# Kernel optimization log

Hardware: AMD Instinct MI355X
Metric: run time of the kernel (lower is better)

The kernel has to match this reference:

```python
"""Hybrid chunk-causal streaming encoder trunk (DEPTH layers) with parallel gated token mixers.

Each layer:
  xn = RMSNorm(x)
  [aq|ak|av|mq|mk|mv|mo|i|f|ga|gm] = xn @ w_in   (single combined input projection)
  A = chunked band attention (own chunk + 8 previous chunks) with learned per-head
      clipped relative-position bias                      -> (B, S, 512)
  M = mLSTM matrix memory (exp input gate, sigmoid forget gate, running-max stabiliser),
      chunkwise-parallel form, causal short conv on q/k, headwise RMSNorm, sigmoid output gate
                                                          -> (B, S, 512)
  y = sigmoid(ga) * (A @ w_att_proj) + sigmoid(gm) * (M @ w_mlstm_proj)
  x = x + y @ w_out
  x = x + relu(RMSNorm(x) @ w_up)^2 @ w_down
Final RMSNorm.
Input x: (BATCH, SEQ, D_MODEL) float32; output: (BATCH, SEQ, D_MODEL).
"""
import math
import jax, jax.numpy as jnp
from jax import lax

D_MODEL = 1024
BATCH = 4
SEQ = 4096
DEPTH = 2

CHUNK = 64
NORM_EPS = 1e-6
ATT_HEADS = 8
ATT_HEAD_DIM = 64
ATT_WIDTH = ATT_HEADS * ATT_HEAD_DIM
LEFT_CHUNKS = 8
BAND_CHUNKS = LEFT_CHUNKS + 1
MAX_REL_DIST = 256
N_REL = 2 * MAX_REL_DIST + 1
MLSTM_HEADS = 4
MLSTM_HEAD_DIM = 128
MLSTM_WIDTH = MLSTM_HEADS * MLSTM_HEAD_DIM
CONV_WIDTH = 4
D_FF = 4 * D_MODEL
IN_SIZES = (ATT_WIDTH, ATT_WIDTH, ATT_WIDTH,
            MLSTM_WIDTH, MLSTM_WIDTH, MLSTM_WIDTH, MLSTM_WIDTH,
            MLSTM_HEADS, MLSTM_HEADS,
            D_MODEL, D_MODEL)
D_IN = 3 * ATT_WIDTH + 4 * MLSTM_WIDTH + 2 * MLSTM_HEADS + 2 * D_MODEL


def rms_norm(x, g):
    xf = x.astype(jnp.float32)
    y = xf * lax.rsqrt(jnp.mean(xf * xf, axis=-1, keepdims=True) + NORM_EPS)
    return (y * g.astype(jnp.float32)).astype(x.dtype)


def causal_depthwise_conv(x, w, bias):
    c = x.shape[-1]
    out = lax.conv_general_dilated(
        x, w[:, None, :].astype(x.dtype), window_strides=(1,),
        padding=[(CONV_WIDTH - 1, 0)], dimension_numbers=('NWC', 'WIO', 'NWC'),
        feature_group_count=c)
    return out + bias.astype(x.dtype)


def chunk_band_attention(q, k, v, rel_bias):
    b, s, h, d = q.shape
    nc = s // CHUNK
    f32 = jnp.float32
    qc = q.astype(f32).reshape(b, nc, CHUNK, h, d)
    pad = ((0, 0), (LEFT_CHUNKS, 0), (0, 0), (0, 0), (0, 0))
    kp = jnp.pad(k.astype(f32).reshape(b, nc, CHUNK, h, d), pad)
    vp = jnp.pad(v.astype(f32).reshape(b, nc, CHUNK, h, d), pad)
    kband = jnp.concatenate([kp[:, j:j + nc] for j in range(BAND_CHUNKS)], axis=2)
    vband = jnp.concatenate([vp[:, j:j + nc] for j in range(BAND_CHUNKS)], axis=2)
    scores = jnp.einsum('bclhd,bckhd->bchlk', qc, kband) * (1.0 / math.sqrt(d))
    t_idx = jnp.arange(CHUNK)[:, None]
    kb_idx = jnp.arange(BAND_CHUNKS * CHUNK)[None, :]
    rel = t_idx - kb_idx + LEFT_CHUNKS * CHUNK
    rel_idx = jnp.clip(rel, -MAX_REL_DIST, MAX_REL_DIST) + MAX_REL_DIST
    bias = rel_bias.astype(f32)[:, rel_idx]
    key_chunk = jnp.arange(nc)[:, None] - LEFT_CHUNKS + kb_idx // CHUNK
    valid = key_chunk >= 0
    scores = scores + bias[None, None]
    scores = jnp.where(valid[None, :, None, None, :], scores, -1e30)
    p = jax.nn.softmax(scores, axis=-1)
    out = jnp.einsum('bchlk,bckhd->bclhd', p, vband)
    return out.reshape(b, s, h * d).astype(q.dtype)


def mlstm_chunkwise(q, k, v, i_pre, f_pre):
    b, s, h, d = q.shape
    nc = s // CHUNK
    L = CHUNK
    f32 = jnp.float32
    q = q.astype(f32).reshape(b, nc, L, h, d)
    k = k.astype(f32).reshape(b, nc, L, h, d) * (1.0 / math.sqrt(d))
    v = v.astype(f32).reshape(b, nc, L, h, d)
    ig = i_pre.astype(f32).reshape(b, nc, L, h)
    logf = jax.nn.log_sigmoid(f_pre.astype(f32)).reshape(b, nc, L, h)
    bcum = jnp.cumsum(logf, axis=2)
    b_last = bcum[:, :, -1]
    a = b_last[:, :, None] - bcum + ig
    m_loc = jnp.max(a, axis=2)
    w = jnp.exp(a - m_loc[:, :, None])
    c_loc = jnp.einsum('bclh,bclhv,bclhk->bchvk', w, v, k)
    n_loc = jnp.einsum('bclh,bclhk->bchk', w, k)

    def step(carry, xs):
        c_prev, n_prev, m_prev = carry
        c_l, n_l, m_l, bl = xs
        m_new = jnp.maximum(bl + m_prev, m_l)
        s_prev = jnp.exp(bl + m_prev - m_new)
        s_loc = jnp.exp(m_l - m_new)
        c_new = s_prev[..., None, None] * c_prev + s_loc[..., None, None] * c_l
        n_new = s_prev[..., None] * n_prev + s_loc[..., None] * n_l
        return (c_new, n_new, m_new), (c_prev, n_prev, m_prev)

    init = (jnp.zeros((b, h, d, d), f32), jnp.zeros((b, h, d), f32), jnp.zeros((b, h), f32))
    xs = (jnp.moveaxis(c_loc, 1, 0), jnp.moveaxis(n_loc, 1, 0),
          jnp.moveaxis(m_loc, 1, 0), jnp.moveaxis(b_last, 1, 0))
    _, (c_st, n_st, m_st) = lax.scan(step, init, xs)
    c_st = jnp.moveaxis(c_st, 0, 1)
    n_st = jnp.moveaxis(n_st, 0, 1)
    m_st = jnp.moveaxis(m_st, 0, 1)

    g = bcum + m_st[:, :, None]
    dmat = bcum[:, :, :, None, :] - bcum[:, :, None, :, :] + ig[:, :, None, :, :]
    causal = jnp.tril(jnp.ones((L, L), dtype=bool))
    dmat = jnp.where(causal[None, None, :, :, None], dmat, -jnp.inf)
    m_t = jnp.maximum(g, jnp.max(dmat, axis=3))
    dw = jnp.exp(dmat - m_t[:, :, :, None, :])
    qk = jnp.einsum('bcthd,bcshd->bctsh', q, k) * dw
    inter = jnp.exp(g - m_t)
    num = (inter[..., None] * jnp.einsum('bchvk,bcthk->bcthv', c_st, q)
           + jnp.einsum('bctsh,bcshv->bcthv', qk, v))
    den = inter * jnp.einsum('bchk,bcthk->bcth', n_st, q) + jnp.sum(qk, axis=3)
    hout = num / jnp.maximum(jnp.abs(den), jnp.exp(-m_t))[..., None]
    return hout.reshape(b, s, h * d)


def hybrid_layer(x, mix_norm_g, w_in, conv_w, conv_b, b_igate, b_fgate, rel_bias,
                 mh_norm_g, w_att_proj, w_mlstm_proj, w_out, ffn_norm_g, w_up, w_down):
    bsz, s, _ = x.shape
    xn = rms_norm(x, mix_norm_g)
    proj = xn @ w_in
    points = []
    acc = 0
    for size in IN_SIZES[:-1]:
        acc += size
        points.append(acc)
    aq, ak, av, mq, mk, mv, mo, ipre, fpre, ga, gm = jnp.split(proj, points, axis=-1)

    att = chunk_band_attention(
        aq.reshape(bsz, s, ATT_HEADS, ATT_HEAD_DIM),
        ak.reshape(bsz, s, ATT_HEADS, ATT_HEAD_DIM),
        av.reshape(bsz, s, ATT_HEADS, ATT_HEAD_DIM), rel_bias)

    mqk = jax.nn.silu(causal_depthwise_conv(jnp.concatenate([mq, mk], axis=-1), conv_w, conv_b))
    mq_c, mk_c = jnp.split(mqk, [MLSTM_WIDTH], axis=-1)
    hm = mlstm_chunkwise(
        mq_c.reshape(bsz, s, MLSTM_HEADS, MLSTM_HEAD_DIM),
        mk_c.reshape(bsz, s, MLSTM_HEADS, MLSTM_HEAD_DIM),
        mv.reshape(bsz, s, MLSTM_HEADS, MLSTM_HEAD_DIM),
        ipre + b_igate, fpre + b_fgate)
    hm = rms_norm(hm.reshape(bsz, s, MLSTM_HEADS, MLSTM_HEAD_DIM),
                  mh_norm_g.reshape(MLSTM_HEADS, MLSTM_HEAD_DIM)).reshape(bsz, s, MLSTM_WIDTH)
    mlstm_out = (jax.nn.sigmoid(mo.astype(jnp.float32)) * hm).astype(x.dtype)

    y = jax.nn.sigmoid(ga) * (att @ w_att_proj) + jax.nn.sigmoid(gm) * (mlstm_out @ w_mlstm_proj)
    x = x + y @ w_out

    hn = rms_norm(x, ffn_norm_g)
    x = x + jnp.square(jax.nn.relu(hn @ w_up)) @ w_down
    return x


def setup_inputs(seed: int = 0) -> dict:
    key = jax.random.key(seed)
    ks = jax.random.split(key, 16)
    f32 = jnp.float32
    nrm = lambda k, shape, scale: jax.random.normal(k, shape, f32) * scale
    return {
        "x": nrm(ks[0], (BATCH, SEQ, D_MODEL), 1.0),
        "mix_norm_g": 1.0 + nrm(ks[1], (DEPTH, D_MODEL), 0.02),
        "w_in": nrm(ks[2], (DEPTH, D_MODEL, D_IN), D_MODEL ** -0.5),
        "conv_w": nrm(ks[3], (DEPTH, CONV_WIDTH, 2 * MLSTM_WIDTH), CONV_WIDTH ** -0.5),
        "conv_b": nrm(ks[4], (DEPTH, 2 * MLSTM_WIDTH), 0.01),
        "b_igate": nrm(ks[5], (DEPTH, MLSTM_HEADS), 0.1),
        "b_fgate": 3.0 + 3.0 * jax.random.uniform(ks[6], (DEPTH, MLSTM_HEADS), f32),
        "rel_bias": nrm(ks[7], (DEPTH, ATT_HEADS, N_REL), 0.2),
        "mh_norm_g": 1.0 + nrm(ks[8], (DEPTH, MLSTM_WIDTH), 0.02),
        "w_att_proj": nrm(ks[9], (DEPTH, ATT_WIDTH, D_MODEL), ATT_WIDTH ** -0.5),
        "w_mlstm_proj": nrm(ks[10], (DEPTH, MLSTM_WIDTH, D_MODEL), MLSTM_WIDTH ** -0.5),
        "w_out": nrm(ks[11], (DEPTH, D_MODEL, D_MODEL), D_MODEL ** -0.5),
        "ffn_norm_g": 1.0 + nrm(ks[12], (DEPTH, D_MODEL), 0.02),
        "w_up": nrm(ks[13], (DEPTH, D_MODEL, D_FF), D_MODEL ** -0.5),
        "w_down": nrm(ks[14], (DEPTH, D_FF, D_MODEL), D_FF ** -0.5),
        "final_norm_g": 1.0 + nrm(ks[15], (D_MODEL,), 0.02),
    }


def reference(x, mix_norm_g, w_in, conv_w, conv_b, b_igate, b_fgate, rel_bias, mh_norm_g,
              w_att_proj, w_mlstm_proj, w_out, ffn_norm_g, w_up, w_down, final_norm_g):
    for l in range(DEPTH):
        x = hybrid_layer(x, mix_norm_g[l], w_in[l], conv_w[l], conv_b[l], b_igate[l], b_fgate[l],
                         rel_bias[l], mh_norm_g[l], w_att_proj[l], w_mlstm_proj[l], w_out[l],
                         ffn_norm_g[l], w_up[l], w_down[l])
    return rms_norm(x, final_norm_g)
```

## Files before the change

### kernel.hip

```cpp
#include <hip/hip_runtime.h>
#include <cstdio>
#include <cstdint>

namespace pg8 {
#define PG8_LAS __attribute__((address_space(3)))
typedef unsigned short bf16_t;
typedef short bf16x8 __attribute__((ext_vector_type(8)));
typedef float f32x4 __attribute__((ext_vector_type(4)));
typedef unsigned u32x4 __attribute__((ext_vector_type(4)));
constexpr int BM = 256, BK = 64, HALF = 128, HTB = HALF * BK * 2  , STAGE_BYTES = 8 * HTB, NXCD = 8, WGM = 8;

__host__ __device__ __forceinline__ int lds_byte(int r, int c) { const int st = (r >> 4) * 2 + (c >> 5), rr = r & 15, cc = c & 31, ob = rr * 64 + cc * 2; return st * 1024 + (ob ^ (((ob >> 9) & 1) << 5)); }
__host__ __device__ __forceinline__ void stage_rc(int b, int& R, int& C) { const int st = b / 1024, sb = b % 1024, swz = sb ^ (((sb >> 9) & 1) << 5); R = (st >> 1) * 16 + swz / 64; C = (st & 1) * 32 + (swz % 64) / 2; }
__host__ __device__ __forceinline__ int perm32(int rho) { const int n = rho >> 4, i = rho & 15; return 8 * (i >> 2) + 4 * n + (i & 3); }

struct Unit { int pm, pn; };
struct Gemm { const bf16_t* A; const bf16_t* Bt; int M, N, K; };

struct StaticOrder {
    int nM, nN, nwg, G, c;
    __host__ __device__ void init(int M, int N, int G_, int c_) { nM = M / BM; nN = N / BM; nwg = nM * nN; G = G_; c = c_; }
    __host__ __device__ bool next(int i, Unit& u) const {
        const long L = (long)i * G + c; if (L >= nwg) return false;
        int wgid = (int)L; { const int q = nwg / NXCD, r = nwg % NXCD, xcd = wgid % NXCD, off = wgid / NXCD; wgid = (xcd < r ? xcd * (q + 1) : r * (q + 1) + (xcd - r) * q) + off; }
        const int nig = WGM * nN, gid = wgid / nig, fm = gid * WGM, gsz = (nM - fm) < WGM ? (nM - fm) : WGM;
        u.pm = fm + ((wgid % nig) % gsz); u.pn = (wgid % nig) / gsz; return true;
    }
    __device__ __forceinline__ void a_ready(const Unit&) const {}
    __device__ __forceinline__ void done(const Unit&) const {}
};

__device__ __forceinline__ unsigned cvt_pk_bf16(float lo, float hi) { unsigned r; asm volatile("v_cvt_pk_bf16_f32 %0, %1, %2" : "=v"(r) : "v"(lo), "v"(hi)); return r; }
__device__ __forceinline__ float bflo(unsigned w) { return __uint_as_float(w << 16); }
__device__ __forceinline__ float bfhi(unsigned w) { return __uint_as_float(w & 0xffff0000u); }
__device__ __forceinline__ float rstd_of(float ss) { return rsqrtf(ss * (1.0f / 1024.0f) + 1e-6f); }
__device__ __forceinline__ float sigm(float x) { return 1.0f / (1.0f + __expf(-x)); }
typedef unsigned u32x2 __attribute__((ext_vector_type(2)));

template <int mode> struct EpiAny {
    static constexpr bool PERM = true, AFTER_DRAIN = false;
    bf16_t* O; int ldc; const bf16_t* Z; const float* ssq_in; const float* base; float* outf; float* ssq_out; bf16_t* O2; int ldc2, split;
    __device__ __forceinline__ void operator()(const f32x4 (&acc)[2][2][4][2], const Unit& u, int wr, int wc, int fr, int fq) const {
        const int row0 = u.pm * BM + wr * 64 + fr, col0 = u.pn * BM + wc * 32 + 8 * fq;
        if (mode == 6) {
            float rs[2][8];
#pragma unroll
            for (int bj = 0; bj < 2; ++bj) { const f32x4 s0 = *(const f32x4*)(ssq_in + col0 + bj * HALF), s1 = *(const f32x4*)(ssq_in + col0 + bj * HALF + 4);
#pragma unroll
                for (int e = 0; e < 4; ++e) { rs[bj][e] = rstd_of(s0[e]); rs[bj][4 + e] = rstd_of(s1[e]); } }
#pragma unroll
            for (int ai = 0; ai < 2; ++ai)
#pragma unroll
                for (int m = 0; m < 4; ++m) {
                    const int row = row0 + ai * HALF + m * 16; bf16_t* rowp = O + (size_t)row * ldc + col0;
#pragma unroll
                    for (int bj = 0; bj < 2; ++bj) {
                        const f32x4 v0 = acc[ai][bj][m][0], v1 = acc[ai][bj][m][1];
                        u32x4 w; w.x = cvt_pk_bf16(v0[0] * rs[bj][0], v0[1] * rs[bj][1]); w.y = cvt_pk_bf16(v0[2] * rs[bj][2], v0[3] * rs[bj][3]);
                        w.z = cvt_pk_bf16(v1[0] * rs[bj][4], v1[1] * rs[bj][5]); w.w = cvt_pk_bf16(v1[2] * rs[bj][6], v1[3] * rs[bj][7]);
                        *(u32x4*)(rowp + bj * HALF) = w;
                    }
                }
        } else if (mode <= 1) {
            bf16_t* ob = O; int ld = ldc, cc = col0;
            if (mode == 0 && u.pn * BM >= split) { ob = O2; ld = ldc2; cc = col0 - split; }
#pragma unroll
            for (int ai = 0; ai < 2; ++ai)
#pragma unroll
                for (int m = 0; m < 4; ++m) {
                    const int row = row0 + ai * HALF + m * 16; const float rs = rstd_of(ssq_in[row]);
                    bf16_t* rowp = ob + (size_t)row * ld + cc;
#pragma unroll
                    for (int bj = 0; bj < 2; ++bj) {
                        f32x4 v0 = acc[ai][bj][m][0] * rs, v1 = acc[ai][bj][m][1] * rs;
                        if (mode == 1) {
#pragma unroll
                            for (int e = 0; e < 4; ++e) { const float a = fmaxf(v0[e], 0.f), b = fmaxf(v1[e], 0.f); v0[e] = a * a; v1[e] = b * b; }
                        }
                        u32x4 w; w.x = cvt_pk_bf16(v0[0], v0[1]); w.y = cvt_pk_bf16(v0[2], v0[3]); w.z = cvt_pk_bf16(v1[0], v1[1]); w.w = cvt_pk_bf16(v1[2], v1[3]);
                        *(u32x4*)(rowp + bj * HALF) = w;
                    }
                }
        } else if (mode == 2) {
#pragma unroll
            for (int ai = 0; ai < 2; ++ai)
#pragma unroll
                for (int m = 0; m < 4; ++m) {
                    const int row = row0 + ai * HALF + m * 16; bf16_t* rowp = O + (size_t)row * ldc + col0;
#pragma unroll
                    for (int bj = 0; bj < 2; ++bj) {
                        const f32x4 v0 = acc[ai][bj][m][0], v1 = acc[ai][bj][m][1];
                        u32x4 w; w.x = cvt_pk_bf16(v0[0], v0[1]); w.y = cvt_pk_bf16(v0[2], v0[3]); w.z = cvt_pk_bf16(v1[0], v1[1]); w.w = cvt_pk_bf16(v1[2], v1[3]);
                        *(u32x4*)(rowp + bj * HALF) = w;
                    }
                }
        } else if (mode <= 4) {
// ... 185 lines not shown
#define MK_ONE_LAUNCH 1
#endif

constexpr int M = 16384, DM = 1024, SEQ = 4096, NCHK = 64, CHK = 64, DFF = 4096, DIN_SRC = 5640;
constexpr int LD1 = 1024, LD2 = 1536, N2_MQ = 0, N2_MO = 512, N2_MK = 1024, T_MK = 0, T_AV = 512, T_MV = 1024;
constexpr int NUNIT = 1024;
constexpr float EPS = 1e-6f;

constexpr size_t MiB = 1u << 20;
constexpr size_t WS_CTL = 0, CTL_ZERO_BYTES = 1 * MiB;
constexpr size_t WS_SSQ = 1 * MiB;
constexpr size_t WS_WG = 1 * MiB + 320 * 1024;
constexpr size_t WS_GATES = 1 * MiB + 512 * 1024;
constexpr size_t WS_NLOC = 2 * MiB;
constexpr size_t WS_MLOC = 2 * MiB + 512 * 1024;
constexpr size_t WS_BLAST = WS_MLOC + 4096, WS_MST = WS_BLAST + 4096;
constexpr size_t WS_W = 3 * MiB;
constexpr size_t W_IN = 0, W_A = (size_t)5632 * 1024, W_M = W_A + 512 * 1024, W_O = W_M + 512 * 1024, W_UP = W_O + 1024 * 1024, W_DN = W_UP + (size_t)4096 * 1024, W_END = W_DN + (size_t)4096 * 1024;
static_assert(WS_W + W_END * 2 <= 34 * MiB, "weights");
constexpr size_t WS_XB = 34 * MiB;
constexpr size_t WS_N1 = 66 * MiB;
constexpr size_t WS_N2 = 98 * MiB;
constexpr size_t WS_T = 146 * MiB;
constexpr size_t WS_MOUT = 146 * MiB;
constexpr size_t WS_Y = 162 * MiB;
constexpr size_t WS_Z = 66 * MiB;
constexpr size_t WS_ATT = 194 * MiB;
constexpr size_t WS_CLOC = 210 * MiB;
constexpr size_t WS_H = 66 * MiB;
constexpr size_t WS_END = 242 * MiB;

constexpr int RING_BYTES = 131072, LDSCTL_OFF = RING_BYTES, MISC_OFF = LDSCTL_OFF + 320, LDS_BYTES = 147456;
constexpr int CW_BAR = 4096;

__device__ __forceinline__ unsigned f2bf(float f) { unsigned u = __builtin_bit_cast(unsigned, f); return (u + 0x7fffu + ((u >> 16) & 1u)) >> 16; }
__device__ __forceinline__ unsigned pk2(float lo, float hi) { return f2bf(lo) | (f2bf(hi) << 16); }
__device__ __forceinline__ float bf2f(bf16 v) { return __uint_as_float(((unsigned)v) << 16); }
__device__ __forceinline__ float blo(unsigned w) { return __uint_as_float(w << 16); }
__device__ __forceinline__ float bhi(unsigned w) { return __uint_as_float(w & 0xffff0000u); }
__device__ __forceinline__ float sigmf(float x) { return 1.0f / (1.0f + __expf(-x)); }
__device__ __forceinline__ float wave_sum(float v) {
#pragma unroll
    for (int o = 1; o < 64; o <<= 1) v += __shfl_xor(v, o);
    return v;
}

__device__ __forceinline__ int win_src_col(int n0) {
    if (n0 >= 3584) return n0 + 8;
    const int blk = n0 >> 9; const int st = blk == 0 ? 0 : blk == 1 ? 512 : blk == 2 ? 1536 : blk == 3 ? 3072 : blk == 4 ? 2048 : blk == 5 ? 1024 : 2560;
    return st + (n0 & 511);
}
__device__ __forceinline__ void transpose_item(const float* W, int ldw, int is_win, const float* g, bf16* WT, int K, int nblk, LAS float* scr, int item, int lane) {
    const int kb = item / nblk, nb = item % nblk, k0 = 64 * kb, n0 = 32 * nb, sc0 = is_win ? win_src_col(n0) : n0;
#pragma unroll 8
    for (int i = 0; i < 32; ++i) { const int kk = 2 * i + (lane >> 5); const float gv = g ? g[k0 + kk] : 1.0f; scr[kk * 33 + (lane & 31)] = W[(size_t)(k0 + kk) * ldw + sc0 + (lane & 31)] * gv; }
    LDS_WAIT(); asm volatile("" ::: "memory");
    const int c = lane & 7;
#pragma unroll
    for (int j = 0; j < 4; ++j) { const int n = (lane >> 3) + 8 * j; const LAS float* s = scr + (8 * c) * 33 + n;
        v4u o; o.x = pk2(s[0 * 33], s[1 * 33]); o.y = pk2(s[2 * 33], s[3 * 33]); o.z = pk2(s[4 * 33], s[5 * 33]); o.w = pk2(s[6 * 33], s[7 * 33]);
        *(v4u*)(WT + (size_t)(n0 + n) * K + k0 + 8 * c) = o; }
    LDS_WAIT(); asm volatile("" ::: "memory");
}

__device__ __forceinline__ void attn_naive(const bf16* n1, const bf16* tT, const float* relb, bf16* att, int bid, int G, int wave, int lane) {
    for (int unit = bid; unit < 256; unit += G) {
        const int b = unit >> 6, c = unit & 63, h = wave, t = lane;
        const size_t tok = (size_t)b * SEQ + c * CHK + t;
        float q[64], acc[64];
        { const v4u* qp = (const v4u*)(n1 + tok * LD1 + h * 64);
#pragma unroll
          for (int i = 0; i < 8; ++i) { const v4u w = qp[i]; q[8 * i + 0] = blo(w.x) * 0.125f; q[8 * i + 1] = bhi(w.x) * 0.125f; q[8 * i + 2] = blo(w.y) * 0.125f; q[8 * i + 3] = bhi(w.y) * 0.125f;
              q[8 * i + 4] = blo(w.z) * 0.125f; q[8 * i + 5] = bhi(w.z) * 0.125f; q[8 * i + 6] = blo(w.w) * 0.125f; q[8 * i + 7] = bhi(w.w) * 0.125f; } }
#pragma unroll
        for (int d = 0; d < 64; ++d) acc[d] = 0.f;
        float mx = -1e30f, l = 0.f;
        const float* bh = relb + h * 513;
        for (int j = (c >= 8 ? 0 : 8 - c); j <= 8; ++j) {
            const size_t ktok0 = (size_t)b * SEQ + (size_t)(c - 8 + j) * CHK;
            for (int u = 0; u < 64; ++u) {
                int uo = u; asm volatile("" : "+v"(uo));
                const bf16* rowp = n1 + (ktok0 + uo) * LD1 + h * 64;
                const v4u* kp = (const v4u*)(rowp + 512); float s = 0.f;
#pragma unroll
                for (int i = 0; i < 8; ++i) { const v4u w = kp[i];
                    s += q[8 * i + 0] * blo(w.x) + q[8 * i + 1] * bhi(w.x) + q[8 * i + 2] * blo(w.y) + q[8 * i + 3] * bhi(w.y) + q[8 * i + 4] * blo(w.z) + q[8 * i + 5] * bhi(w.z) + q[8 * i + 6] * blo(w.w) + q[8 * i + 7] * bhi(w.w); }
                int rel = t - u + 64 * (8 - j); rel = rel < -256 ? -256 : (rel > 256 ? 256 : rel);
                s += bh[rel + 256];
                if (s > mx) { const float corr = __expf(mx - s); l *= corr;
#pragma unroll
                    for (int d = 0; d < 64; ++d) acc[d] *= corr;
                    mx = s; }
                const float p = __expf(s - mx); l += p;
                const bf16* vp = tT + (size_t)(T_AV + h * 64) * M + (ktok0 + uo);
#pragma unroll
                for (int d = 0; d < 64; ++d) acc[d] += p * bf2f(vp[(size_t)d * M]);
            }
        }
        const float inv = 1.0f / l;
        v4u* op = (v4u*)(att + tok * 512 + h * 64);
#pragma unroll
        for (int i = 0; i < 8; ++i) { v4u o; o.x = pk2(acc[8 * i + 0] * inv, acc[8 * i + 1] * inv); o.y = pk2(acc[8 * i + 2] * inv, acc[8 * i + 3] * inv); o.z = pk2(acc[8 * i + 4] * inv, acc[8 * i + 5] * inv); o.w = pk2(acc[8 * i + 6] * inv, acc[8 * i + 7] * inv); op[i] = o; }
    }
}

typedef short bf16x8_t __attribute__((ext_vector_type(8)));
typedef float f32x16_t __attribute__((ext_vector_type(16)));
typedef float f32x2_t __attribute__((ext_vector_type(2))); typedef __bf16 bf16x2_t __attribute__((ext_vector_type(2)));
__device__ __forceinline__ unsigned cvtpk(float lo, float hi) { f32x2_t v = {lo, hi}; bf16x2_t b = __builtin_convertvector(v, bf16x2_t); return __builtin_bit_cast(unsigned, b); }
__device__ __forceinline__ void attn_mfma(const bf16* n1, const bf16* tT, const float* relb, bf16* att, LAS float* ldsf, int bid, int G, int wave, int lane) {
    constexpr float LOG2E = 1.4426950408889634f, SC = 0.125f * LOG2E;
    const int h = wave, r32 = lane & 31, hi = lane >> 5;
    LAS float* ext = ldsf + wave * 384;
    for (int r = lane; r < 384; r += 64) { const int rel = r - 63; const int idx = (rel > 256 ? 256 : rel) + 256; ext[r] = relb[h * 513 + idx] * LOG2E; }
    const float bconst = relb[h * 513 + 512] * LOG2E;
// ... 250 lines not shown
        dsum += __shfl_xor(dsum, 32);
        const float den = in_t * nq + dsum, inv = 1.0f / fmaxf(fabsf(den), __expf(-mt_t));
        float ss = 0.f;
#pragma unroll
        for (int vb = 0; vb < 4; ++vb)
#pragma unroll
            for (int i = 0; i < 16; ++i) { const float hv = num[vb][i] * inv; num[vb][i] = hv; ss += hv * hv; }
        ss += __shfl_xor(ss, 32);
        const float rms = rsqrtf(ss * (1.0f / 128.0f) + EPS);
#pragma unroll
        for (int vb = 0; vb < 4; ++vb)
#pragma unroll
            for (int g4 = 0; g4 < 4; ++g4) { const int v0 = vb * 32 + 8 * g4 + 4 * hi;
                const unsigned long long mo = *(const unsigned long long*)(n2 + (tok0 + t) * LD2 + N2_MO + h * 128 + v0); const f32x4 gg = *(const f32x4*)(mhg + h * 128 + v0);
                const float o0 = sigmf(blo((unsigned)mo)) * num[vb][4 * g4 + 0] * rms * gg.x, o1 = sigmf(bhi((unsigned)mo)) * num[vb][4 * g4 + 1] * rms * gg.y;
                const float o2 = sigmf(blo((unsigned)(mo >> 32))) * num[vb][4 * g4 + 2] * rms * gg.z, o3 = sigmf(bhi((unsigned)(mo >> 32))) * num[vb][4 * g4 + 3] * rms * gg.w;
                *(unsigned long long*)(mout + (tok0 + t) * 512 + h * 128 + v0) = (unsigned long long)cvtpk(o0, o1) | ((unsigned long long)cvtpk(o2, o3) << 32); }
    }
}

__device__ __forceinline__ void mlstm_local_naive(const bf16* n2, const bf16* tT, const float* gates, const float* cw, const float* cb, bf16* cloc, float* nloc, float* mloc, float* blast, float* lds, int bid, int G, int tid) {
    float* KS = lds; float* WV = lds + 8192; float* sm = lds + 16384;
    for (int unit = bid; unit < NUNIT; unit += G) {
        const int b = unit >> 8, c = (unit >> 2) & 63, h = unit & 3; const size_t tok0 = (size_t)b * SEQ + c * CHK;
        if (tid < 64) { sm[tid] = gates[(tok0 + tid) * 8 + 4 + h]; sm[64 + tid] = gates[(tok0 + tid) * 8 + h]; }
        __syncthreads();
        if (tid == 0) { float cum = 0.f; for (int l = 0; l < 64; ++l) { cum += sm[l]; sm[128 + l] = cum; }
            float mxa = -INFINITY; for (int l = 0; l < 64; ++l) { const float a = cum - sm[128 + l] + sm[64 + l]; sm[192 + l] = a; mxa = fmaxf(mxa, a); }
            for (int l = 0; l < 64; ++l) sm[192 + l] = __expf(sm[192 + l] - mxa);
            sm[256] = mxa; sm[257] = cum; }
        __syncthreads();
        for (int e = tid; e < 8192; e += 512) { const int l = e >> 7, d = e & 127, pos = c * CHK + l, ch = 512 + h * 128 + d;
            float a = cb[ch];
#pragma unroll
            for (int j = 0; j < 4; ++j) { const int p = pos - 3 + j; if (p >= 0) a += cw[j * 1024 + ch] * bf2f(n2[((size_t)b * SEQ + p) * LD2 + N2_MK + h * 128 + d]); }
            KS[e] = a * sigmf(a) * 0.08838834764831845f;
            WV[e] = sm[192 + l] * bf2f(tT[(size_t)(T_MV + h * 128 + d) * M + tok0 + l]); }
        __syncthreads();
        { const int k = tid & 127, vg = tid >> 7; float a[32];
#pragma unroll
          for (int i = 0; i < 32; ++i) a[i] = 0.f;
          for (int l = 0; l < 64; ++l) { const float kk = KS[l * 128 + k];
#pragma unroll
              for (int i = 0; i < 32; ++i) a[i] += WV[l * 128 + vg * 32 + i] * kk; }
          bf16* cp = cloc + (size_t)unit * 16384 + (size_t)(vg * 32) * 128 + k;
#pragma unroll
          for (int i = 0; i < 32; ++i) cp[i * 128] = (bf16)f2bf(a[i]); }
        if (tid < 128) { float s = 0.f; for (int l = 0; l < 64; ++l) s += sm[192 + l] * KS[l * 128 + tid]; nloc[unit * 128 + tid] = s; }
        if (tid == 0) { mloc[unit] = sm[256]; blast[unit] = sm[257]; }
        __syncthreads();
    }
}

__device__ __forceinline__ void mlstm_scan(bf16* cloc, float* nloc, const float* mloc, const float* blast, float* mst, int bid, int G, int tid) {
    const int gt = bid * 512 + tid, NT = G * 512;
    for (int it = gt; it < 16 * 8192; it += NT) {
        const int bh = it >> 13, e2 = it & 8191, b = bh >> 2, h = bh & 3; float C0 = 0.f, C1 = 0.f, m = 0.f;
        unsigned* base = (unsigned*)cloc + e2; const int u0 = b * NCHK * 4 + h;
        unsigned w[8]; float ml[8], bl[8];
#pragma unroll
        for (int i = 0; i < 8; ++i) { const int unit = u0 + 4 * i; w[i] = base[(size_t)unit * 8192]; ml[i] = mloc[unit]; bl[i] = blast[unit]; }
        for (int c0 = 0; c0 < NCHK; c0 += 8) {
#pragma unroll
            for (int i = 0; i < 8; ++i) {
                const int unit = u0 + 4 * (c0 + i); const unsigned wc = w[i]; const float mlc = ml[i], blc = bl[i];
                if (c0 + 8 < NCHK) { const int un = unit + 32; w[i] = base[(size_t)un * 8192]; ml[i] = mloc[un]; bl[i] = blast[un]; }
                base[(size_t)unit * 8192] = pk2(C0, C1);
                if (e2 == 0) mst[unit] = m;
                const float mn = fmaxf(blc + m, mlc), sp = __expf(blc + m - mn), sl = __expf(mlc - mn);
                C0 = sp * C0 + sl * blo(wc); C1 = sp * C1 + sl * bhi(wc); m = mn;
            }
        }
    }
    for (int it = gt; it < 16 * 128; it += NT) {
        const int bh = it >> 7, k = it & 127, b = bh >> 2, h = bh & 3; float n = 0.f, m = 0.f;
        for (int c = 0; c < NCHK; ++c) { const int unit = (b * NCHK + c) * 4 + h; const float ml = mloc[unit], bl = blast[unit];
            const float nl = nloc[unit * 128 + k]; nloc[unit * 128 + k] = n;
            const float mn = fmaxf(bl + m, ml), sp = __expf(bl + m - mn), sl = __expf(ml - mn);
            n = sp * n + sl * nl; m = mn; }
    }
}

__device__ __forceinline__ void mlstm_out_naive(const bf16* n2, const bf16* tT, const float* gates, const float* cw, const float* cb, const bf16* cst, const float* nst, const float* mst, const float* mhg, bf16* mout, float* lds, int bid, int G, int tid) {
    constexpr int QP = 129, DP = 65;
    float* QS = lds; float* KS = lds + 64 * QP; float* VS = lds + 2 * 64 * QP; float* DS = VS + 8192; float* sm = DS + 64 * DP;
    for (int unit = bid; unit < NUNIT; unit += G) {
        const int b = unit >> 8, c = (unit >> 2) & 63, h = unit & 3; const size_t tok0 = (size_t)b * SEQ + c * CHK;
        for (int e = tid; e < 8192; e += 512) { const int l = e >> 7, d = e & 127, pos = c * CHK + l, chq = h * 128 + d, chk = 512 + chq;
            float aq = cb[chq], ak = cb[chk];
#pragma unroll
            for (int j = 0; j < 4; ++j) { const int p = pos - 3 + j; if (p >= 0) { const bf16* rp = n2 + ((size_t)b * SEQ + p) * LD2; aq += cw[j * 1024 + chq] * bf2f(rp[N2_MQ + chq]); ak += cw[j * 1024 + chk] * bf2f(rp[N2_MK + chq]); } }
            QS[l * QP + d] = aq * sigmf(aq); KS[l * QP + d] = ak * sigmf(ak) * 0.08838834764831845f;
            VS[e] = bf2f(tT[(size_t)(T_MV + chq) * M + tok0 + l]); }
        if (tid < 64) { sm[tid] = gates[(tok0 + tid) * 8 + 4 + h]; sm[64 + tid] = gates[(tok0 + tid) * 8 + h]; }
        __syncthreads();
        if (tid == 0) { float cum = 0.f, pm = -INFINITY; const float ms = mst[unit];
            for (int t = 0; t < 64; ++t) { cum += sm[t]; sm[128 + t] = cum; pm = fmaxf(pm, sm[64 + t] - cum); const float g = cum + ms, mt = fmaxf(g, cum + pm); sm[192 + t] = mt; sm[256 + t] = __expf(g - mt); } }
        __syncthreads();
        for (int e = tid; e < 4096; e += 512) { const int t = e >> 6, s = e & 63; float val = 0.f;
            if (s <= t) { float dot = 0.f;
#pragma unroll 8
                for (int d = 0; d < 128; ++d) dot += QS[t * QP + d] * KS[s * QP + d];
                val = dot * __expf(sm[128 + t] - sm[128 + s] + sm[64 + s] - sm[192 + t]); }
            DS[t * DP + s] = val; }
        __syncthreads();
        if (tid < 64) { const int t = tid; float sq = 0.f, sd = 0.f;
            for (int k = 0; k < 128; ++k) sq += nst[unit * 128 + k] * QS[t * QP + k];
            for (int s = 0; s < 64; ++s) sd += DS[t * DP + s];
            const float den = sm[256 + t] * sq + sd; sm[320 + t] = fmaxf(fabsf(den), __expf(-sm[192 + t])); }
        const int v = tid & 127, tg = tid >> 7; float a[16];
#pragma unroll
        for (int i = 0; i < 16; ++i) a[i] = 0.f;
        { const bf16* crow = cst + (size_t)unit * 16384 + (size_t)v * 128;
          for (int k = 0; k < 128; ++k) { const float cv = bf2f(crow[k]);
#pragma unroll
              for (int i = 0; i < 16; ++i) a[i] += cv * QS[(tg * 16 + i) * QP + k]; } }
#pragma unroll
        for (int i = 0; i < 16; ++i) a[i] *= sm[256 + tg * 16 + i];
        for (int s = 0; s < 64; ++s) { const float vv = VS[s * 128 + v];
#pragma unroll
            for (int i = 0; i < 16; ++i) a[i] += DS[(tg * 16 + i) * DP + s] * vv; }
        __syncthreads();
        float* HS = KS;
#pragma unroll
        for (int i = 0; i < 16; ++i) HS[(tg * 16 + i) * QP + v] = a[i] / sm[320 + tg * 16 + i];
        __syncthreads();
        if (tid < 64) { float s = 0.f; for (int k = 0; k < 128; ++k) { const float x = HS[tid * QP + k]; s += x * x; } sm[384 + tid] = rsqrtf(s * (1.0f / 128.0f) + EPS); }
        __syncthreads();
        for (int e = tid; e < 8192; e += 512) { const int t = e >> 7, vv = e & 127;
            const float mo = bf2f(n2[(tok0 + t) * LD2 + N2_MO + h * 128 + vv]);
// ... 103 lines not shown
        float* ssqA = ssq + (size_t)(2 * layer) * M; float* ssqF = ssq + (size_t)(2 * layer + 1) * M; float* ssqN = ssq + (size_t)(2 * layer + 2) * M;
        const float* xres = layer == 0 ? x_in : xout;

        if ((SEL == SEL_ALL || SEL == SEL_PRO) && kind == K_PRO) {
            LAS float* scr = (LAS float*)(ldsl + wave * 16384);
            const float* w_in = INP(2) + (size_t)layer * DM * DIN_SRC; const float* g_mix = INP(1) + layer * DM;
            const float* w_a = INP(9) + (size_t)layer * 512 * DM; const float* w_m = INP(10) + (size_t)layer * 512 * DM;
            const float* w_o = INP(11) + (size_t)layer * DM * DM; const float* g_ffn = INP(12) + layer * DM;
            const float* w_up = INP(13) + (size_t)layer * DM * DFF; const float* w_dn = INP(14) + (size_t)layer * DFF * DM;
            constexpr int I_IN = 16 * 176, I_A = 8 * 32, I_M = 8 * 32, I_O = 16 * 32, I_UP = 16 * 128, I_DN = 64 * 32, NITEMS = I_IN + I_A + I_M + I_O + I_UP + I_DN;
            for (int it = gw; it < NITEMS; it += NGW) {
                int r = it;
                if (r < I_IN) { transpose_item(w_in, DIN_SRC, 1, g_mix, Wb + W_IN, 1024, 176, scr, r, lane); continue; } r -= I_IN;
                if (r < I_A) { transpose_item(w_a, DM, 0, nullptr, Wb + W_A, 512, 32, scr, r, lane); continue; } r -= I_A;
                if (r < I_M) { transpose_item(w_m, DM, 0, nullptr, Wb + W_M, 512, 32, scr, r, lane); continue; } r -= I_M;
                if (r < I_O) { transpose_item(w_o, DM, 0, nullptr, Wb + W_O, 1024, 32, scr, r, lane); continue; } r -= I_O;
                if (r < I_UP) { transpose_item(w_up, DFF, 0, g_ffn, Wb + W_UP, 1024, 128, scr, r, lane); continue; } r -= I_UP;
                transpose_item(w_dn, DM, 0, nullptr, Wb + W_DN, 4096, 32, scr, r, lane);
            }
            for (int i = bid * 512 + tid; i < 8 * 1024; i += G * 512) { const int j = i >> 10, k = i & 1023; wg[i] = g_mix[k] * w_in[(size_t)k * DIN_SRC + 3584 + j]; }
            if (layer == 0) {
                for (int i = bid * 512 + tid; i < 4 * M; i += G * 512) ssq[M + i] = 0.f;
                for (int m = gw; m < M; m += NGW) {
                    const f32x4* xr = (const f32x4*)(x_in + (size_t)m * DM) + lane; f32x4 v[4]; float s = 0.f;
#pragma unroll
                    for (int j = 0; j < 4; ++j) { v[j] = xr[64 * j]; s += (v[j].x * v[j].x + v[j].y * v[j].y) + (v[j].z * v[j].z + v[j].w * v[j].w); }
                    s = wave_sum(s); if (lane == 0) ssq[m] = s;
                    unsigned long long* o8 = (unsigned long long*)(xb + (size_t)m * DM) + lane;
#pragma unroll
                    for (int j = 0; j < 4; ++j) o8[64 * j] = (unsigned long long)pk2(v[j].x, v[j].y) | ((unsigned long long)pk2(v[j].z, v[j].w) << 32);
                }
            }
        } else if ((SEL == SEL_ALL || SEL == SEL_FIN) && kind == K_FIN) {
            const float* gf = INP(15);
            for (int m = gw; m < M; m += NGW) {
                const float rs = rsqrtf(ssqN[m] * (1.0f / 1024.0f) + EPS);
                f32x4* xr = (f32x4*)(xout + (size_t)m * DM) + lane; const f32x4* gr = (const f32x4*)gf + lane;
#pragma unroll
                for (int j = 0; j < 4; ++j) { const f32x4 v = xr[64 * j], g = gr[64 * j]; xr[64 * j] = v * rs * g; }
            }
        } else if ((SEL == SEL_ALL || SEL == SEL_B) && kind == K_B) {
#if FAST_ATTN
            attn_mfma(n1, tT, INP(7) + (size_t)layer * 8 * 513, att, (LAS float*)ldsl, bid, G, wave, lane);
            __syncthreads();
#else
            attn_naive(n1, tT, INP(7) + (size_t)layer * 8 * 513, att, bid, G, wave, lane);
#endif
#if FAST_LOCAL
            mlstm_local_mfma(tT, gates, INP(3) + (size_t)layer * 4096, INP(4) + (size_t)layer * 1024, cloc, nloc, mloc, blast, (LAS float*)ldsl, bid, G, wave, lane);
#else
            mlstm_local_naive(n2, tT, gates, INP(3) + (size_t)layer * 4096, INP(4) + (size_t)layer * 1024, cloc, nloc, mloc, blast, (float*)lds, bid, G, tid);
#endif
        } else if ((SEL == SEL_ALL || SEL == SEL_C) && kind == K_C) {
            mlstm_scan(cloc, nloc, mloc, blast, mst, bid, G, tid);
#if FAST_OUT
            conv_prepass(n2, INP(3) + (size_t)layer * 4096, INP(4) + (size_t)layer * 1024, n1, bid, G, tid);
#endif
        } else if ((SEL == SEL_ALL || SEL == SEL_D) && kind == K_D) {
#if FAST_OUT
            mlstm_out_mfma(n1, n2, tT, gates, cloc, nloc, mst, INP(8) + (size_t)layer * 512, mout, (LAS float*)ldsl, bid, G, wave, lane);
#else
            mlstm_out_naive(n2, tT, gates, INP(3) + (size_t)layer * 4096, INP(4) + (size_t)layer * 1024, cloc, nloc, mst, INP(8) + (size_t)layer * 512, mout, (float*)lds, bid, G, tid);
#endif
        } else if ((SEL == SEL_ALL || SEL == SEL_GEMM) && kind <= K_H && kind != K_A2) {
#ifndef GATES_ON
#define GATES_ON 1
#endif
#ifdef GEMM_ONLY
#define GEMM_ON(k) ((k) == GEMM_ONLY)
#else
#define GEMM_ON(k) true
#endif
            pg8::StaticOrder S;
#define RUN_GEMM_X(MODE, MR_, CU_, A_, BT_, N_, K_, O_, LDC_, Z_, SSQI_, BASE_, OUTF_, SSQO_, O2_, LDC2_, SPLIT_) do { pg8::Gemm g; g.A = (A_); g.Bt = (BT_); g.M = (MR_); g.N = (N_); g.K = (K_); \
                pg8::EpiAny<MODE> E; E.O = (O_); E.ldc = (LDC_); E.Z = (Z_); E.ssq_in = (SSQI_); E.base = (BASE_); E.outf = (OUTF_); E.ssq_out = (SSQO_); E.O2 = (O2_); E.ldc2 = (LDC2_); E.split = (SPLIT_); \
                S.init((MR_), (N_), G, (CU_)); pg8::gemm_phase<pg8::EpiAny<MODE>, pg8::StaticOrder, true, true>(ldsl, g, S, E); } while (0)
#define RUN_GEMM(MODE, A_, BT_, N_, K_, O_, LDC_, Z_, SSQI_, BASE_, OUTF_, SSQO_) RUN_GEMM_X(MODE, M, bid, A_, BT_, N_, K_, O_, LDC_, Z_, SSQI_, BASE_, OUTF_, SSQO_, nullptr, 0, 0)
            if (GEMM_ON(K_A) && kind == K_A) {
                RUN_GEMM_X(0, M, bid, xb, Wb + W_IN, 2560, 1024, n1, LD1, nullptr, ssqA, nullptr, nullptr, nullptr, n2, LD2, 1024);
                RUN_GEMM_X(6, 1536, (bid + G / 2) % G, Wb + W_IN + (size_t)2048 * 1024, xb, M, 1024, tT, M, nullptr, ssqA, nullptr, nullptr, nullptr, nullptr, 0, 0);
            }
            else if (GEMM_ON(K_E1) && kind == K_E1) RUN_GEMM(2, att, Wb + W_A, 1024, 512, Yb, 1024, nullptr, nullptr, nullptr, nullptr, nullptr);
            else if (GEMM_ON(K_E2) && kind == K_E2) RUN_GEMM(3, xb, Wb + W_IN + (size_t)3584 * 1024, 1024, 1024, Yb, 1024, nullptr, ssqA, nullptr, nullptr, nullptr);
            else if (GEMM_ON(K_E3) && kind == K_E3) RUN_GEMM(2, mout, Wb + W_M, 1024, 512, Zb, 1024, nullptr, nullptr, nullptr, nullptr, nullptr);
            else if (GEMM_ON(K_E4) && kind == K_E4) RUN_GEMM(4, xb, Wb + W_IN + (size_t)4608 * 1024, 1024, 1024, Yb, 1024, Zb, ssqA, nullptr, nullptr, nullptr);
            else if (GEMM_ON(K_F) && kind == K_F)  RUN_GEMM(5, Yb, Wb + W_O, 1024, 1024, xb, 1024, nullptr, nullptr, xres, xout, ssqF);
            else if (GEMM_ON(K_G) && kind == K_G)  RUN_GEMM(1, xb, Wb + W_UP, 4096, 1024, Hb, DFF, nullptr, ssqF, nullptr, nullptr, nullptr);
            else if (GEMM_ON(K_H)) RUN_GEMM(5, Hb, Wb + W_DN, 1024, 4096, xb, 1024, nullptr, nullptr, xout, xout, ssqN);
        } else if ((SEL == SEL_ALL || SEL == SEL_GATES) && kind == K_A2) {
                const float* bi = INP(5) + layer * 4; const float* bf_ = INP(6) + layer * 4;
                for (int m = gw; m < M; m += NGW) {
                    const f32x4* xr = (const f32x4*)(xres + (size_t)m * DM) + lane; f32x4 v[4]; float s = 0.f; float d[8];
#pragma unroll
                    for (int j = 0; j < 4; ++j) { v[j] = xr[64 * j]; s += (v[j].x * v[j].x + v[j].y * v[j].y) + (v[j].z * v[j].z + v[j].w * v[j].w); }
#pragma unroll
                    for (int q = 0; q < 8; ++q) { const f32x4* wr_ = (const f32x4*)(wg + q * 1024) + lane; float a = 0.f;
#pragma unroll
                        for (int j = 0; j < 4; ++j) { const f32x4 w = wr_[64 * j]; a += (v[j].x * w.x + v[j].y * w.y) + (v[j].z * w.z + v[j].w * w.w); }
                        d[q] = wave_sum(a); }
                    s = wave_sum(s); const float rs = rsqrtf(s * (1.0f / 1024.0f) + EPS);
                    float val = d[0];
#pragma unroll
                    for (int q = 1; q < 8; ++q) val = (lane == q) ? d[q] : val;
                    if (lane < 4) gates[(size_t)m * 8 + lane] = val * rs + bi[lane];
                    else if (lane < 8) { const float f = val * rs + bf_[lane - 4]; gates[(size_t)m * 8 + lane] = fminf(f, 0.f) - log1pf(__expf(-fabsf(f))); }
                }
        }
        const bool seam = !(kind == K_A || kind == K_E1 || kind == K_E2 || kind == K_E3);
        if (seam && step + 1 < args.ph_hi) { if (MK_ONE_LAUNCH) xcd_barrier(bar); }
#ifdef PROBE_REPEAT
        if ((PROBE_REPEAT_COND) && prep + 1 < PROBE_REPEAT) { ++prep; } else { prep = 0; ++step; }
#else
        ++step;
#endif
    }
}

extern "C" void kernel_launch(void* const* d_in, const int* in_sizes, int n_in, void* d_out, int out_size, void* d_ws, size_t ws_size, hipStream_t stream) {
    static int grid = 0;
    if (grid == 0) {
        if (n_in != 16 || in_sizes[0] != M * DM || out_size != M * DM || ws_size < WS_END) { fprintf(stderr, "kernel_launch: unexpected shapes (n_in %d, in0 %d, out %d, ws %zu)\n", n_in, n_in > 0 ? in_sizes[0] : -1, out_size, ws_size); grid = -1; return; }
        int dev = 0, cus = 0;
        if (hipGetDevice(&dev) != hipSuccess || hipDeviceGetAttribute(&cus, hipDeviceAttributeMultiprocessorCount, dev) != hipSuccess) { grid = -1; return; }
        bool ok = true;
#if MK_ONE_LAUNCH
        ok &= hipFuncSetAttribute((const void*)mk_fwd<SEL_ALL>, hipFuncAttributeMaxDynamicSharedMemorySize, LDS_BYTES) == hipSuccess;
#endif
#if !MK_ONE_LAUNCH
        ok &= hipFuncSetAttribute((const void*)mk_fwd<SEL_PRO>, hipFuncAttributeMaxDynamicSharedMemorySize, LDS_BYTES) == hipSuccess;
        ok &= hipFuncSetAttribute((const void*)mk_fwd<SEL_FIN>, hipFuncAttributeMaxDynamicSharedMemorySize, LDS_BYTES) == hipSuccess;
        ok &= hipFuncSetAttribute((const void*)mk_fwd<SEL_B>, hipFuncAttributeMaxDynamicSharedMemorySize, LDS_BYTES) == hipSuccess;
        ok &= hipFuncSetAttribute((const void*)mk_fwd<SEL_C>, hipFuncAttributeMaxDynamicSharedMemorySize, LDS_BYTES) == hipSuccess;
        ok &= hipFuncSetAttribute((const void*)mk_fwd<SEL_D>, hipFuncAttributeMaxDynamicSharedMemorySize, LDS_BYTES) == hipSuccess;
        ok &= hipFuncSetAttribute((const void*)mk_fwd<SEL_GATES>, hipFuncAttributeMaxDynamicSharedMemorySize, LDS_BYTES) == hipSuccess;
        ok &= hipFuncSetAttribute((const void*)mk_fwd<SEL_GEMM>, hipFuncAttributeMaxDynamicSharedMemorySize, LDS_BYTES) == hipSuccess;
#endif
        if (!ok) { fprintf(stderr, "kernel_launch: hipFuncSetAttribute failed\n"); grid = -1; return; }
        (void)hipGetLastError();
        if (cus < 256) { fprintf(stderr, "kernel_launch: needs 256 CUs, device has %d\n", cus); grid = -1; return; }
        grid = 256;
    }
    if (grid < 0) return;
    if (hipMemsetAsync((char*)d_ws + WS_CTL, 0, CTL_ZERO_BYTES, stream) != hipSuccess) return;
    Args a{};
    for (int i = 0; i < 16; ++i) a.in[i] = (const float*)d_in[i];
    a.out = (float*)d_out; a.ws = (unsigned char*)d_ws;
#if MK_ONE_LAUNCH
    {
        a.ph_lo = 0; a.ph_hi = N_STEPS;
        hipLaunchKernelGGL(mk_fwd<SEL_ALL>, dim3(grid), dim3(512), LDS_BYTES, stream, a);
    }
#else
    {
        int s = 0;
        while (s < N_STEPS) {
            int e = s + 1;
            const int k = (s == 0 || s == STEP_PRO1 || s == STEP_FIN) ? -1 : (s - 1) % KPL;
            if (k == K_E1) e = s + 4;
            a.ph_lo = s; a.ph_hi = e;
// ... 13 lines not shown
```

Baseline: 1.815 ms.

## Tile gates projection through LDS, deepen scan prefetch, batch transpose loads

The gate projection now stages the gate weights and 64-row blocks of x in LDS. Each thread computes one (row, gate) dot product, which replaces the per-row wave reductions that used shuffles. The mLSTM chunk scan doubles its software prefetch depth from 8 to 16, and the weight transpose issues all 32 global loads before writing to LDS to raise memory-level parallelism. Probe-only dry-run flags are added to the GEMM epilogue and the scan. The gates phase assumes 512 threads and enough LDS, and it adds block barriers.

```diff
diff --git a/kernel.hip b/kernel.hip
--- a/kernel.hip
+++ b/kernel.hip
@@ -39,9 +39,12 @@
 
 template <int mode> struct EpiAny {
     static constexpr bool PERM = true, AFTER_DRAIN = false;
-    bf16_t* O; int ldc; const bf16_t* Z; const float* ssq_in; const float* base; float* outf; float* ssq_out; bf16_t* O2; int ldc2, split;
+    bf16_t* O; int ldc; const bf16_t* Z; const float* ssq_in; const float* base; float* outf; float* ssq_out; bf16_t* O2; int ldc2, split; int dry;
     __device__ __forceinline__ void operator()(const f32x4 (&acc)[2][2][4][2], const Unit& u, int wr, int wc, int fr, int fq) const {
         const int row0 = u.pm * BM + wr * 64 + fr, col0 = u.pn * BM + wc * 32 + 8 * fq;
+#ifdef PROBE_REPEAT
+        if (dry) { asm volatile("" :: "v"(acc[0][0][0][0][0]), "v"(acc[1][1][3][1][3])); return; }
+#endif
         if (mode == 6) {
             float rs[2][8];
 #pragma unroll
@@ -333,8 +336,11 @@
 }
 __device__ __forceinline__ void transpose_item(const float* W, int ldw, int is_win, const float* g, bf16* WT, int K, int nblk, LAS float* scr, int item, int lane) {
     const int kb = item / nblk, nb = item % nblk, k0 = 64 * kb, n0 = 32 * nb, sc0 = is_win ? win_src_col(n0) : n0;
-#pragma unroll 8
-    for (int i = 0; i < 32; ++i) { const int kk = 2 * i + (lane >> 5); const float gv = g ? g[k0 + kk] : 1.0f; scr[kk * 33 + (lane & 31)] = W[(size_t)(k0 + kk) * ldw + sc0 + (lane & 31)] * gv; }
+    float tv[32];
+#pragma unroll
+    for (int i = 0; i < 32; ++i) { const int kk = 2 * i + (lane >> 5); tv[i] = W[(size_t)(k0 + kk) * ldw + sc0 + (lane & 31)]; }
+#pragma unroll
+    for (int i = 0; i < 32; ++i) { const int kk = 2 * i + (lane >> 5); const float gv = g ? g[k0 + kk] : 1.0f; scr[kk * 33 + (lane & 31)] = tv[i] * gv; }
     LDS_WAIT(); asm volatile("" ::: "memory");
     const int c = lane & 7;
 #pragma unroll
@@ -342,6 +348,39 @@
         v4u o; o.x = pk2(s[0 * 33], s[1 * 33]); o.y = pk2(s[2 * 33], s[3 * 33]); o.z = pk2(s[4 * 33], s[5 * 33]); o.w = pk2(s[6 * 33], s[7 * 33]);
         *(v4u*)(WT + (size_t)(n0 + n) * K + k0 + 8 * c) = o; }
     LDS_WAIT(); asm volatile("" ::: "memory");
+}
+
+__device__ __forceinline__ void gates_phase(const float* x, const float* wg, const float* bi, const float* bf_, float* gates, LAS float* ldsf, int bid, int tid) {
+    constexpr int XP = 132, WP = 1028;
+    LAS float* WS = ldsf; LAS float* XS = ldsf + 8 * WP;
+    for (int i = tid; i < 8 * 256; i += 512) { const int g = i >> 8, k4 = i & 255; *(LAS f32x4*)(WS + g * WP + 4 * k4) = *(const f32x4*)(wg + g * 1024 + 4 * k4); }
+    const int lr = tid >> 5, lc = tid & 31, row = tid >> 3, gate = tid & 7, lane = tid & 63;
+    for (int rb = bid; rb < M / 64; rb += 256) {
+        const float* xb0 = x + (size_t)rb * 64 * DM;
+        f32x4 pre[4];
+#pragma unroll
+        for (int i = 0; i < 4; ++i) pre[i] = *(const f32x4*)(xb0 + (size_t)(lr + 16 * i) * DM + 4 * lc);
+        float acc = 0.f, ss = 0.f;
+        for (int kc = 0; kc < 8; ++kc) {
+            __syncthreads();
+#pragma unroll
+            for (int i = 0; i < 4; ++i) *(LAS f32x4*)(XS + (lr + 16 * i) * XP + 4 * lc) = pre[i];
+            if (kc + 1 < 8) {
+#pragma unroll
+                for (int i = 0; i < 4; ++i) pre[i] = *(const f32x4*)(xb0 + (size_t)(lr + 16 * i) * DM + (kc + 1) * 128 + 4 * lc);
+            }
+            __syncthreads();
+            const LAS float* xr = XS + row * XP; const LAS float* wr = WS + gate * WP + kc * 128;
+#pragma unroll 8
+            for (int k4 = 0; k4 < 32; ++k4) { const f32x4 xv = *(const LAS f32x4*)(xr + 4 * k4), wv = *(const LAS f32x4*)(wr + 4 * k4);
+                acc += (xv.x * wv.x + xv.y * wv.y) + (xv.z * wv.z + xv.w * wv.w); ss += (xv.x * xv.x + xv.y * xv.y) + (xv.z * xv.z + xv.w * xv.w); }
+        }
+        const float rs = rsqrtf(ss * (1.0f / 1024.0f) + EPS);
+        float val = acc * rs + (gate < 4 ? bi[gate] : bf_[gate - 4]);
+        if (gate >= 4) val = fminf(val, 0.f) - log1pf(__expf(-fabsf(val)));
+        gates[((size_t)rb * 64 + row) * 8 + gate] = val;
+    }
+    __syncthreads();
 }
 
 __device__ __forceinline__ void attn_naive(const bf16* n1, const bf16* tT, const float* relb, bf16* att, int bid, int G, int wave, int lane) {
@@ -698,21 +737,22 @@
     }
 }
 
-__device__ __forceinline__ void mlstm_scan(bf16* cloc, float* nloc, const float* mloc, const float* blast, float* mst, int bid, int G, int tid) {
+__device__ __forceinline__ void mlstm_scan(bf16* cloc, float* nloc, const float* mloc, const float* blast, float* mst, int bid, int G, int tid, int dry) {
     const int gt = bid * 512 + tid, NT = G * 512;
     for (int it = gt; it < 16 * 8192; it += NT) {
         const int bh = it >> 13, e2 = it & 8191, b = bh >> 2, h = bh & 3; float C0 = 0.f, C1 = 0.f, m = 0.f;
         unsigned* base = (unsigned*)cloc + e2; const int u0 = b * NCHK * 4 + h;
-        unsigned w[8]; float ml[8], bl[8];
-#pragma unroll
-        for (int i = 0; i < 8; ++i) { const int unit = u0 + 4 * i; w[i] = base[(size_t)unit * 8192]; ml[i] = mloc[unit]; bl[i] = blast[unit]; }
-        for (int c0 = 0; c0 < NCHK; c0 += 8) {
-#pragma unroll
-            for (int i = 0; i < 8; ++i) {
+        constexpr int PD = 16;
+        unsigned w[PD]; float ml[PD], bl[PD];
+#pragma unroll
+        for (int i = 0; i < PD; ++i) { const int unit = u0 + 4 * i; w[i] = base[(size_t)unit * 8192]; ml[i] = mloc[unit]; bl[i] = blast[unit]; }
+        for (int c0 = 0; c0 < NCHK; c0 += PD) {
+#pragma unroll
+            for (int i = 0; i < PD; ++i) {
                 const int unit = u0 + 4 * (c0 + i); const unsigned wc = w[i]; const float mlc = ml[i], blc = bl[i];
-                if (c0 + 8 < NCHK) { const int un = unit + 32; w[i] = base[(size_t)un * 8192]; ml[i] = mloc[un]; bl[i] = blast[un]; }
-                base[(size_t)unit * 8192] = pk2(C0, C1);
-                if (e2 == 0) mst[unit] = m;
+                if (c0 + PD < NCHK) { const int un = unit + 4 * PD; w[i] = base[(size_t)un * 8192]; ml[i] = mloc[un]; bl[i] = blast[un]; }
+                if (!dry) base[(size_t)unit * 8192] = pk2(C0, C1);
+                if (e2 == 0 && !dry) mst[unit] = m;
                 const float mn = fmaxf(blc + m, mlc), sp = __expf(blc + m - mn), sl = __expf(mlc - mn);
                 C0 = sp * C0 + sl * blo(wc); C1 = sp * C1 + sl * bhi(wc); m = mn;
             }
@@ -721,7 +761,7 @@
     for (int it = gt; it < 16 * 128; it += NT) {
         const int bh = it >> 7, k = it & 127, b = bh >> 2, h = bh & 3; float n = 0.f, m = 0.f;
         for (int c = 0; c < NCHK; ++c) { const int unit = (b * NCHK + c) * 4 + h; const float ml = mloc[unit], bl = blast[unit];
-            const float nl = nloc[unit * 128 + k]; nloc[unit * 128 + k] = n;
+            const float nl = nloc[unit * 128 + k]; if (!dry) nloc[unit * 128 + k] = n;
             const float mn = fmaxf(bl + m, ml), sp = __expf(bl + m - mn), sl = __expf(ml - mn);
             n = sp * n + sl * nl; m = mn; }
     }
@@ -931,7 +971,7 @@
             mlstm_local_naive(n2, tT, gates, INP(3) + (size_t)layer * 4096, INP(4) + (size_t)layer * 1024, cloc, nloc, mloc, blast, (float*)lds, bid, G, tid);
 #endif
         } else if ((SEL == SEL_ALL || SEL == SEL_C) && kind == K_C) {
-            mlstm_scan(cloc, nloc, mloc, blast, mst, bid, G, tid);
+            mlstm_scan(cloc, nloc, mloc, blast, mst, bid, G, tid, prep);
 #if FAST_OUT
             conv_prepass(n2, INP(3) + (size_t)layer * 4096, INP(4) + (size_t)layer * 1024, n1, bid, G, tid);
 #endif
@@ -952,7 +992,7 @@
 #endif
             pg8::StaticOrder S;
 #define RUN_GEMM_X(MODE, MR_, CU_, A_, BT_, N_, K_, O_, LDC_, Z_, SSQI_, BASE_, OUTF_, SSQO_, O2_, LDC2_, SPLIT_) do { pg8::Gemm g; g.A = (A_); g.Bt = (BT_); g.M = (MR_); g.N = (N_); g.K = (K_); \
-                pg8::EpiAny<MODE> E; E.O = (O_); E.ldc = (LDC_); E.Z = (Z_); E.ssq_in = (SSQI_); E.base = (BASE_); E.outf = (OUTF_); E.ssq_out = (SSQO_); E.O2 = (O2_); E.ldc2 = (LDC2_); E.split = (SPLIT_); \
+                pg8::EpiAny<MODE> E; E.O = (O_); E.ldc = (LDC_); E.Z = (Z_); E.ssq_in = (SSQI_); E.base = (BASE_); E.outf = (OUTF_); E.ssq_out = (SSQO_); E.O2 = (O2_); E.ldc2 = (LDC2_); E.split = (SPLIT_); E.dry = prep; \
                 S.init((MR_), (N_), G, (CU_)); pg8::gemm_phase<pg8::EpiAny<MODE>, pg8::StaticOrder, true, true>(ldsl, g, S, E); } while (0)
 #define RUN_GEMM(MODE, A_, BT_, N_, K_, O_, LDC_, Z_, SSQI_, BASE_, OUTF_, SSQO_) RUN_GEMM_X(MODE, M, bid, A_, BT_, N_, K_, O_, LDC_, Z_, SSQI_, BASE_, OUTF_, SSQO_, nullptr, 0, 0)
             if (GEMM_ON(K_A) && kind == K_A) {
@@ -967,23 +1007,7 @@
             else if (GEMM_ON(K_G) && kind == K_G)  RUN_GEMM(1, xb, Wb + W_UP, 4096, 1024, Hb, DFF, nullptr, ssqF, nullptr, nullptr, nullptr);
             else if (GEMM_ON(K_H)) RUN_GEMM(5, Hb, Wb + W_DN, 1024, 4096, xb, 1024, nullptr, nullptr, xout, xout, ssqN);
         } else if ((SEL == SEL_ALL || SEL == SEL_GATES) && kind == K_A2) {
-                const float* bi = INP(5) + layer * 4; const float* bf_ = INP(6) + layer * 4;
-                for (int m = gw; m < M; m += NGW) {
-                    const f32x4* xr = (const f32x4*)(xres + (size_t)m * DM) + lane; f32x4 v[4]; float s = 0.f; float d[8];
-#pragma unroll
-                    for (int j = 0; j < 4; ++j) { v[j] = xr[64 * j]; s += (v[j].x * v[j].x + v[j].y * v[j].y) + (v[j].z * v[j].z + v[j].w * v[j].w); }
-#pragma unroll
-                    for (int q = 0; q < 8; ++q) { const f32x4* wr_ = (const f32x4*)(wg + q * 1024) + lane; float a = 0.f;
-#pragma unroll
-                        for (int j = 0; j < 4; ++j) { const f32x4 w = wr_[64 * j]; a += (v[j].x * w.x + v[j].y * w.y) + (v[j].z * w.z + v[j].w * w.w); }
-                        d[q] = wave_sum(a); }
-                    s = wave_sum(s); const float rs = rsqrtf(s * (1.0f / 1024.0f) + EPS);
-                    float val = d[0];
-#pragma unroll
-                    for (int q = 1; q < 8; ++q) val = (lane == q) ? d[q] : val;
-                    if (lane < 4) gates[(size_t)m * 8 + lane] = val * rs + bi[lane];
-                    else if (lane < 8) { const float f = val * rs + bf_[lane - 4]; gates[(size_t)m * 8 + lane] = fminf(f, 0.f) - log1pf(__expf(-fabsf(f))); }
-                }
+            gates_phase(xres, wg, INP(5) + layer * 4, INP(6) + layer * 4, gates, (LAS float*)ldsl, bid, tid);
         }
         const bool seam = !(kind == K_A || kind == K_E1 || kind == K_E2 || kind == K_E3);
         if (seam && step + 1 < args.ph_hi) { if (MK_ONE_LAUNCH) xcd_barrier(bar); }
```

Measured after the change: 1.669 ms. -8.1%, faster.
